# Optimization experiments

Hardware: AMD Instinct MI355X
Metric: run time of the kernel (lower is better)

Reference implementation:

```python
import jax, jax.numpy as jnp
from jax import lax

D_MODEL = 1024
BATCH = 32
SEQ = 2048
DEPTH = 2

GRID_W = 64
Q_BLOCK = 128
ROPE_THETA = 10000.0
NORM_EPS = 1e-6
MLA_HEADS = 8
MLA_Q_RANK = 384
MLA_KV_RANK = 256
MLA_NOPE_DIM = 64
MLA_ROPE_DIM = 32
MLA_V_DIM = 64
MLA_QK_DIM = MLA_NOPE_DIM + MLA_ROPE_DIM
MLA_OUT = MLA_HEADS * MLA_V_DIM
GQA_Q_HEADS = 8
GQA_KV_HEADS = 2
GQA_GROUP = GQA_Q_HEADS // GQA_KV_HEADS
GQA_HEAD_DIM = 64
GQA_OUT = GQA_Q_HEADS * GQA_HEAD_DIM
N_BRANCHES = 2
D_FF = 2816
N_MOD = 9
IN_SIZES = (MLA_Q_RANK, MLA_KV_RANK, MLA_ROPE_DIM,
            GQA_Q_HEADS * GQA_HEAD_DIM, GQA_KV_HEADS * GQA_HEAD_DIM, GQA_KV_HEADS * GQA_HEAD_DIM,
            N_BRANCHES * D_MODEL)
D_IN = sum(IN_SIZES)


def _rmsnorm(x, g):
    x32 = x.astype(jnp.float32)
    y = x32 * lax.rsqrt(jnp.mean(x32 * x32, axis=-1, keepdims=True) + NORM_EPS)
    return (y * g.astype(jnp.float32)).astype(x.dtype)


def _split_cols(z, sizes):
    out, start = [], 0
    for s in sizes:
        out.append(z[..., start:start + s])
        start += s
    return out


def _rope_tables(pos, dim):
    inv = ROPE_THETA ** (-jnp.arange(0, dim, 2, dtype=jnp.float32) / dim)
    ang = pos.astype(jnp.float32)[:, None] * inv[None, :]
    return jnp.cos(ang), jnp.sin(ang)


def _apply_rope(x, cos, sin):
    x32 = x.astype(jnp.float32)
    x1, x2 = jnp.split(x32, 2, axis=-1)
    c = cos[None, :, None, :]
    s = sin[None, :, None, :]
    return jnp.concatenate([x1 * c - x2 * s, x2 * c + x1 * s], axis=-1).astype(x.dtype)


def _axial_rope(x, row_cs, col_cs):
    half = x.shape[-1] // 2
    return jnp.concatenate([_apply_rope(x[..., :half], *row_cs),
                            _apply_rope(x[..., half:], *col_cs)], axis=-1)


def _block_attention(q, k, v, scale):
    B, S, Hk, G, Dq = q.shape
    nb = S // Q_BLOCK
    qb = q.reshape(B, nb, Q_BLOCK, Hk, G, Dq).transpose(1, 0, 2, 3, 4, 5)

    def one_block(q_blk):
        s = jnp.einsum('bqhgd,bshd->bhgqs', q_blk, k, preferred_element_type=jnp.float32) * scale
        p = jax.nn.softmax(s, axis=-1).astype(v.dtype)
        return jnp.einsum('bhgqs,bshd->bqhgd', p, v)

    o = lax.map(one_block, qb)
    return o.transpose(1, 0, 2, 3, 4, 5).reshape(B, S, Hk * G * v.shape[-1])


def _swiglu(x, w_in, w_out):
    a, b = jnp.split(x @ w_in, 2, axis=-1)
    return (jax.nn.silu(a) * b) @ w_out


def _modulate(xn, shift, scale):
    return xn * (1.0 + scale) + shift


def _mla(z_q, z_kv, z_kr, q_a_norm, w_uq, kv_a_norm, w_ukv, qk_q_norm, qk_k_norm, pos_cs):
    B, S, _ = z_q.shape
    q = (_rmsnorm(z_q, q_a_norm) @ w_uq).reshape(B, S, MLA_HEADS, MLA_QK_DIM)
    kv = (_rmsnorm(z_kv, kv_a_norm) @ w_ukv).reshape(B, S, MLA_HEADS, MLA_NOPE_DIM + MLA_V_DIM)
    k_nope, v = kv[..., :MLA_NOPE_DIM], kv[..., MLA_NOPE_DIM:]
    k_pe = jnp.broadcast_to(z_kr[:, :, None, :], (B, S, MLA_HEADS, MLA_ROPE_DIM))
    k = jnp.concatenate([k_nope, k_pe], axis=-1)
    q = _rmsnorm(q, qk_q_norm)
    k = _rmsnorm(k, qk_k_norm)
    q = jnp.concatenate([q[..., :MLA_NOPE_DIM], _apply_rope(q[..., MLA_NOPE_DIM:], *pos_cs)], axis=-1)
    k = jnp.concatenate([k[..., :MLA_NOPE_DIM], _apply_rope(k[..., MLA_NOPE_DIM:], *pos_cs)], axis=-1)
    return _block_attention(q[:, :, :, None, :], k, v, MLA_QK_DIM ** -0.5)


def _gqa_axial(z_q, z_k, z_v, q_norm, k_norm, row_cs, col_cs):
    B, S, _ = z_q.shape
    q = _rmsnorm(z_q.reshape(B, S, GQA_Q_HEADS, GQA_HEAD_DIM), q_norm)
    k = _rmsnorm(z_k.reshape(B, S, GQA_KV_HEADS, GQA_HEAD_DIM), k_norm)
    v = z_v.reshape(B, S, GQA_KV_HEADS, GQA_HEAD_DIM)
    q = _axial_rope(q, row_cs, col_cs).reshape(B, S, GQA_KV_HEADS, GQA_GROUP, GQA_HEAD_DIM)
    k = _axial_rope(k, row_cs, col_cs)
    return _block_attention(q, k, v, GQA_HEAD_DIM ** -0.5)


def setup_inputs(seed: int = 0) -> dict:
    key = jax.random.key(seed)
    ks = jax.random.split(key, 24)
    f32 = jnp.float32

    def w(k, shape, fan_in):
        return jax.random.normal(k, shape, f32) * (fan_in ** -0.5)

    def gain(k, shape):
        return 1.0 + 0.02 * jax.random.normal(k, shape, f32)

    L = DEPTH
    return {
        'x': jax.random.normal(ks[0], (BATCH, SEQ, D_MODEL), f32),
        'c': jax.random.normal(ks[1], (BATCH, D_MODEL), f32),
        'w_ada': w(ks[2], (L, D_MODEL, N_MOD * D_MODEL), D_MODEL),
        'b_ada': 0.02 * jax.random.normal(ks[3], (L, N_MOD * D_MODEL), f32),
        'norm_ffn1': gain(ks[4], (L, D_MODEL)),
        'w_ffn1_in': w(ks[5], (L, D_MODEL, 2 * D_FF), D_MODEL),
        'w_ffn1_out': w(ks[6], (L, D_FF, D_MODEL), D_FF),
        'norm_mix': gain(ks[7], (L, D_MODEL)),
        'w_in': w(ks[8], (L, D_MODEL, D_IN), D_MODEL),
        'mla_q_a_norm': gain(ks[9], (L, MLA_Q_RANK)),
        'mla_w_uq': w(ks[10], (L, MLA_Q_RANK, MLA_HEADS * MLA_QK_DIM), MLA_Q_RANK),
        'mla_kv_a_norm': gain(ks[11], (L, MLA_KV_RANK)),
        'mla_w_ukv': w(ks[12], (L, MLA_KV_RANK, MLA_HEADS * (MLA_NOPE_DIM + MLA_V_DIM)), MLA_KV_RANK),
        'mla_qk_q_norm': gain(ks[13], (L, MLA_QK_DIM)),
        'mla_qk_k_norm': gain(ks[14], (L, MLA_QK_DIM)),
        'gqa_q_norm': gain(ks[15], (L, GQA_HEAD_DIM)),
        'gqa_k_norm': gain(ks[16], (L, GQA_HEAD_DIM)),
        'w_branch_mla': w(ks[17], (L, MLA_OUT, D_MODEL), MLA_OUT),
        'w_branch_gqa': w(ks[18], (L, GQA_OUT, D_MODEL), GQA_OUT),
        'w_out': w(ks[19], (L, D_MODEL, D_MODEL), D_MODEL),
        'norm_ffn2': gain(ks[20], (L, D_MODEL)),
        'w_ffn2_in': w(ks[21], (L, D_MODEL, 2 * D_FF), D_MODEL),
        'w_ffn2_out': w(ks[22], (L, D_FF, D_MODEL), D_FF),
    }


def reference(x, c, w_ada, b_ada, norm_ffn1, w_ffn1_in, w_ffn1_out, norm_mix, w_in,
              mla_q_a_norm, mla_w_uq, mla_kv_a_norm, mla_w_ukv, mla_qk_q_norm, mla_qk_k_norm,
              gqa_q_norm, gqa_k_norm, w_branch_mla, w_branch_gqa, w_out,
              norm_ffn2, w_ffn2_in, w_ffn2_out):
    B, S, D = x.shape
    rows = S // GRID_W
    t = jnp.arange(S)
    row = jnp.repeat(jnp.arange(rows), GRID_W)
    col = jnp.tile(jnp.arange(GRID_W), rows)
    pos_cs = _rope_tables(t, MLA_ROPE_DIM)
    row_cs = _rope_tables(row, GQA_HEAD_DIM // 2)
    col_cs = _rope_tables(col, GQA_HEAD_DIM // 2)
    c_act = jax.nn.silu(c)

    h = x
    for l in range(DEPTH):
        mod = (c_act @ w_ada[l] + b_ada[l]).reshape(B, N_MOD, 1, D)
        sh1, sc1, g1, sh2, sc2, g2, sh3, sc3, g3 = [mod[:, i] for i in range(N_MOD)]

        u = _modulate(_rmsnorm(h, norm_ffn1[l]), sh1, sc1)
        h = h + 0.5 * g1 * _swiglu(u, w_ffn1_in[l], w_ffn1_out[l])

        u = _modulate(_rmsnorm(h, norm_mix[l]), sh2, sc2)
        z_q, z_kv, z_kr, z_gq, z_gk, z_gv, z_gate = _split_cols(u @ w_in[l], IN_SIZES)
        o_mla = _mla(z_q, z_kv, z_kr, mla_q_a_norm[l], mla_w_uq[l], mla_kv_a_norm[l], mla_w_ukv[l],
                     mla_qk_q_norm[l], mla_qk_k_norm[l], pos_cs)
        o_gqa = _gqa_axial(z_gq, z_gk, z_gv, gqa_q_norm[l], gqa_k_norm[l], row_cs, col_cs)
        gate_mla, gate_gqa = jnp.split(jax.nn.sigmoid(z_gate), N_BRANCHES, axis=-1)
        merged = gate_mla * (o_mla @ w_branch_mla[l]) + gate_gqa * (o_gqa @ w_branch_gqa[l])
        h = h + g2 * (merged @ w_out[l])

        u = _modulate(_rmsnorm(h, norm_ffn2[l]), sh3, sc3)
        h = h + 0.5 * g3 * _swiglu(u, w_ffn2_in[l], w_ffn2_out[l])
    return h
```

## Files before the change

kernel.hip:

```cpp
#include <hip/hip_runtime.h>
#include <hip/hip_cooperative_groups.h>
#include <cstdio>
#include <cstdint>
namespace cg = cooperative_groups;

namespace pg8 {
#define PG8_LAS __attribute__((address_space(3)))
#define PG8_GAS __attribute__((address_space(1)))
typedef unsigned short bf16_t;
typedef short bf16x8 __attribute__((ext_vector_type(8)));
typedef float f32x4 __attribute__((ext_vector_type(4)));
typedef unsigned u32x4 __attribute__((ext_vector_type(4)));
constexpr int BM = 256, BK = 64, HALF = 128, HTB = HALF * BK * 2  , STAGE_BYTES = 8 * HTB, NXCD = 8, WGM = 8;

__host__ __device__ __forceinline__ int lds_byte(int r, int c) { const int st = (r >> 4) * 2 + (c >> 5), rr = r & 15, cc = c & 31, ob = rr * 64 + cc * 2; return st * 1024 + (ob ^ (((ob >> 9) & 1) << 5)); }
__host__ __device__ __forceinline__ void stage_rc(int b, int& R, int& C) { const int st = b / 1024, sb = b % 1024, swz = sb ^ (((sb >> 9) & 1) << 5); R = (st >> 1) * 16 + swz / 64; C = (st & 1) * 32 + (swz % 64) / 2; }
__host__ __device__ __forceinline__ int perm32(int rho) { const int n = rho >> 4, i = rho & 15; return 8 * (i >> 2) + 4 * n + (i & 3); }

struct Unit { int pm, pn; };
struct Gemm { const bf16_t* A; const bf16_t* Bt; int M, N, K, lda; };

struct StaticOrder {
    int nM, nN, nwg, G, c, rev;
    __host__ __device__ void init(int M, int N, int G_, int c_, int rev_ = 0) { nM = M / BM; nN = N / BM; nwg = nM * nN; G = G_; c = c_; rev = rev_; }
// ... 342 lines not shown
        case 6: K = 512; Nd = 1024; Ns = 1024; off = 13402112; in_idx = 18; break;
        case 7: K = 1024; Nd = 1024; Ns = 1024; off = 13926400; in_idx = 19; break;
        case 8: K = 1024; Nd = 5632; Ns = 5632; off = 14974976; in_idx = 21; break;
        default: K = 2816; Nd = 1024; Ns = 1024; off = 20742144; in_idx = 22; break;
    }
}
__device__ __forceinline__ int mat_items(int mat) {
    switch (mat) { case 0: case 8: return 2816; case 1: case 9: return 1408; case 2: return 1792; case 3: return 144; case 4: return 128; case 5: case 6: return 256; default: return 512; }
}
constexpr int ITEMS_PER_LAYER = 2816 + 1408 + 1792 + 144 + 128 + 256 + 256 + 512 + 2816 + 1408;

__device__ __forceinline__ void cvt_item(const float* W, int K, int Ns, int src0, const float* gain, float cscale, bf16* WT, int n0, int k0, LAS float* scr, int lane) {
    float v_[32];
#pragma unroll
    for (int i = 0; i < 32; ++i) {
        const int kk = 2 * i + (lane >> 5);
        v_[i] = 0.f;
        if (src0 >= 0) v_[i] = W[(size_t)(k0 + kk) * Ns + src0 + (lane & 31)];
    }
#pragma unroll
    for (int i = 0; i < 32; ++i) {
        const int kk = 2 * i + (lane >> 5);
        float v = v_[i] * cscale;
        if (gain) v *= gain[k0 + kk];
        scr[kk * 33 + (lane & 31)] = v;
    }
    asm volatile("s_waitcnt lgkmcnt(0)" ::: "memory");
    const int c = lane & 7;
#pragma unroll
    for (int j = 0; j < 4; ++j) {
        const int n = (lane >> 3) + 8 * j; const LAS float* s = scr + (8 * c) * 33 + n;
        v4u o; o.x = pk2(s[0 * 33], s[1 * 33]); o.y = pk2(s[2 * 33], s[3 * 33]); o.z = pk2(s[4 * 33], s[5 * 33]); o.w = pk2(s[6 * 33], s[7 * 33]);
        *(v4u*)(WT + (size_t)(n0 + n) * K + k0 + 8 * c) = o;
    }
    asm volatile("s_waitcnt lgkmcnt(0)" ::: "memory");
}

struct Args { const float* in[23]; float* out; unsigned char* ws; int pad[2]; };
__device__ __forceinline__ const float* in_sel(const Args& a, int idx) {
    switch (idx) {
        case 5: return uni(a.in[5]); case 6: return uni(a.in[6]); case 8: return uni(a.in[8]); case 9: return uni(a.in[9]); case 10: return uni(a.in[10]); case 11: return uni(a.in[11]); case 12: return uni(a.in[12]);
        case 17: return uni(a.in[17]); case 18: return uni(a.in[18]); case 19: return uni(a.in[19]); case 21: return uni(a.in[21]); default: return uni(a.in[22]);
    }
}
__device__ __forceinline__ void p0_prologue(Frame& F, const Args& A, unsigned char* ws) {
    LAS float* scr = (LAS float*)(F.lds + F.wave * 16384);
    const int gw = F.vcu * NWAVES + F.wave, NGW = F.G * NWAVES;
    bf16* WT = (bf16*)(ws + WS_WT);
    for (int it = gw; it < DEPTH * ITEMS_PER_LAYER; it += NGW) {
        const int l = it / ITEMS_PER_LAYER; int r = it % ITEMS_PER_LAYER; int mat = 0;
        for (;;) { const int n = mat_items(mat); if (r < n) break; r -= n; ++mat; }
        int K, Nd, Ns, in_idx, gain_idx; size_t off; mat_info(mat, K, Nd, Ns, off, in_idx, gain_idx);
        const int nblk = Nd / 32, kb = r / nblk, nb = r % nblk, n0 = nb * 32, k0 = kb * 64;
        int src0 = n0; float cscale = 1.0f;
        if (mat == 0 || mat == 8) { const int pn = n0 >> 8, rr = n0 & 255, bj = rr >> 7, cc = rr & 127; src0 = bj * FF + 128 * pn + cc; cscale = bj == 0 ? 1.4426950408889634f : 0.6931471805599453f; }
        else if (mat == 2) { src0 = (n0 < 2048) ? 1440 + n0 : (n0 < 2816) ? 672 + (n0 - 2048) : (n0 < 3488) ? (n0 - 2816) : -1; if (n0 < 2048) cscale = 1.4426950408889634f; }
        const float* W = in_sel(A, in_idx) + (size_t)l * K * Ns;
        const float* gain = gain_idx >= 0 ? in_sel(A, gain_idx) + (size_t)l * K : nullptr;
        cvt_item(W, K, Ns, src0, gain, cscale, WT + (size_t)l * LW + off, n0, k0, scr, F.lane);
    }
    {
        f32x2* CS = (f32x2*)(ws + WS_CS);
        for (int idx = (F.vcu * NTHR + F.tid); idx < 2048 * 16; idx += F.G * NTHR) {
            const int pos = idx >> 4, i = idx & 15;
            const float inv = exp2f(-(float)i * (13.287712379549449f / 16.0f));
            const float ang = (float)pos * inv;
            const double rev = (double)ang * 0.15915494309189535;
            const float fr = (float)(rev - __builtin_rint(rev));
            CS[idx] = (f32x2){__builtin_amdgcn_cosf(fr), __builtin_amdgcn_sinf(fr)};
        }
    }
    __syncthreads();
    {
        LAS float* cs = (LAS float*)F.lds;
        const float* c = uni(A.in[1]);
        float* mod = (float*)(ws + WS_MOD);
        for (int it = F.vcu; it < DEPTH * (NMODC / 64); it += F.G) {
            for (int idx = F.tid; idx < 32 * 1024; idx += NTHR) { const int k = idx >> 5, b = idx & 31; const float v = c[b * 1024 + k]; cs[idx] = v / (1.0f + __expf(-v)); }
            __syncthreads();
            const int l = it / (NMODC / 64), jb = it % (NMODC / 64), col = jb * 64 + F.lane;
            const float* w = uni(A.in[2]) + (size_t)l * 1024 * NMODC + col;
            float acc[32];
#pragma unroll
            for (int b = 0; b < 32; ++b) acc[b] = 0.f;
            const int kbeg = F.wave * 128;
#pragma unroll 4
            for (int k = kbeg; k < kbeg + 128; ++k) {
                const float wv = w[(size_t)k * NMODC];
                const LAS f32x4* cr = (const LAS f32x4*)(cs + k * 32);
#pragma unroll
                for (int b4 = 0; b4 < 8; ++b4) { const f32x4 cv = cr[b4]; acc[4 * b4] += cv[0] * wv; acc[4 * b4 + 1] += cv[1] * wv; acc[4 * b4 + 2] += cv[2] * wv; acc[4 * b4 + 3] += cv[3] * wv; }
            }
            __syncthreads();
            LAS float* red = (LAS float*)F.lds;
#pragma unroll
            for (int b = 0; b < 32; ++b) red[(F.wave * 32 + b) * 64 + F.lane] = acc[b];
            __syncthreads();
#pragma unroll
            for (int q = 0; q < 4; ++q) {
                const int idx = F.tid + NTHR * q, b = idx >> 6, cc = idx & 63;
                float sum = uni(A.in[3])[(size_t)l * NMODC + jb * 64 + cc];
#pragma unroll
                for (int wv = 0; wv < 8; ++wv) sum += red[(wv * 32 + b) * 64 + cc];
                mod[((size_t)l * 32 + b) * NMODC + jb * 64 + cc] = sum;
            }
            __syncthreads();
        }
    }
}

template <int CTRL> __device__ __forceinline__ float dppf(float v) { return __builtin_bit_cast(float, __builtin_amdgcn_update_dpp(0, __builtin_bit_cast(int, v), CTRL, 0xF, 0xF, true)); }
__device__ __forceinline__ float row8_sum(float v) { v += dppf<0xB1>(v); v += dppf<0x4E>(v); v += dppf<0x141>(v); return v; }
__device__ __forceinline__ float row16_sum(float v) { v = row8_sum(v); v += dppf<0x140>(v); return v; }
__device__ __forceinline__ f32x4 ld4bf(const bf16* p) { const v2u w = *(const GASP v2u*)p; return (f32x4){__uint_as_float(w.x << 16), __uint_as_float(w.x & 0xffff0000u), __uint_as_float(w.y << 16), __uint_as_float(w.y & 0xffff0000u)}; }
__device__ __forceinline__ f32x4 up4(v2u w) { return (f32x4){__uint_as_float(w.x << 16), __uint_as_float(w.x & 0xffff0000u), __uint_as_float(w.y << 16), __uint_as_float(w.y & 0xffff0000u)}; }
__device__ __forceinline__ v2u pk4(f32x4 v) { v2u w; w.x = pk2(v[0], v[1]); w.y = pk2(v[2], v[3]); return w; }
__device__ __forceinline__ float dot4(f32x4 x) { return (x[0] * x[0] + x[1] * x[1]) + (x[2] * x[2] + x[3] * x[3]); }
__device__ __forceinline__ f32x4 rope4(f32x4 y, f32x4 cA, f32x4 cB, bool hi) {
    f32x4 p; p[0] = __shfl_xor(y[0], 4); p[1] = __shfl_xor(y[1], 4); p[2] = __shfl_xor(y[2], 4); p[3] = __shfl_xor(y[3], 4);
    if (!hi) p = -p;
    return (f32x4){y[0] * cA[0] + p[0] * cA[1], y[1] * cA[2] + p[1] * cA[3], y[2] * cB[0] + p[2] * cB[1], y[3] * cB[2] + p[3] * cB[3]};
}

__device__ __forceinline__ void norm_phase(Frame& F, const void* h, int h_bf, const float* gain, const float* sh, const float* sc, bf16* U) {
    const int lw = F.xr * NWAVES + F.wave, NLW = F.nx * NWAVES;
    for (int lb = lw; lb < 256; lb += NLW) {
        const int blk = 256 * F.xid + lb;
        const int m0 = blk * 32, b = m0 >> 11;
        f32x4 A[4], B[4];
#pragma unroll
        for (int j = 0; j < 4; ++j) {
            const int col = 256 * j + 4 * F.lane;
            A[j] = *(const GASP f32x4*)(gain + col) * (*(const GASP f32x4*)(sc + (size_t)b * NMODC + col) + 1.0f);
            B[j] = *(const GASP f32x4*)(sh + (size_t)b * NMODC + col);
        }
#pragma unroll 4
        for (int r = 0; r < 32; ++r) {
            const int m = m0 + r;
            f32x4 v[4]; float s = 0.f;
            if (h_bf) {
                const bf16* xr = (const bf16*)h + (size_t)m * DM + 4 * F.lane;
#pragma unroll
                for (int j = 0; j < 4; ++j) { v[j] = ld4bf(xr + 256 * j); s += dot4(v[j]); }
            } else {
                const f32x4* xr = (const f32x4*)((const float*)h + (size_t)m * DM) + F.lane;
#pragma unroll
                for (int j = 0; j < 4; ++j) { v[j] = *(const GASP f32x4*)(xr + 64 * j); s += dot4(v[j]); }
            }
            s = row16_sum(s); s += __shfl_xor(s, 16); s += __shfl_xor(s, 32);
            const float rstd = rsqrtf(s * (1.f / DM) + EPS);
            v2u* o8 = (v2u*)(U + (size_t)m * DM) + F.lane;
#pragma unroll
            for (int j = 0; j < 4; ++j) *(GASP v2u*)(o8 + 64 * j) = pk4(v[j] * rstd * A[j] + B[j]);
        }
    }
}

__device__ __forceinline__ void pp1_phase(Frame& F, unsigned char* ws, const bf16* ZG, const bf16* ZM, const float* gqn, const float* gkn) {
    float* RSQ = (float*)(ws + WS_RSQ); float* RSKV = (float*)(ws + WS_RSKV);
    bf16* QG = (bf16*)(ws + WS_QG); bf16* KG = (bf16*)(ws + WS_KG); bf16* VTG = (bf16*)(ws + WS_VTG);
    const float* CS = (const float*)(ws + WS_CS);
    const int lane = F.lane, a = lane & 15;
    const f32x4 gq4 = *(const GASP f32x4*)(gqn + 4 * a), gk4 = *(const GASP f32x4*)(gkn + 4 * a);
    const bool hi = (a & 4) != 0;
    LAS bf16* stage = (LAS bf16*)F.lds;
    for (int lc = F.xr; lc < 64; lc += F.nx) {
        const int ch = 64 * F.xid + lc;
        const int lr0 = ch * 64, bl = lr0 >> 11, s0 = lr0 & 2047;
#pragma unroll 1
        for (int i0 = 0; i0 < 8; i0 += 4) {
            v2u zq0[4], zq1[4], zkv[4], rw[4][3]; f32x4 cAa[4], cBa[4];
#pragma unroll
            for (int u = 0; u < 4; ++u) {
                const int tk = F.wave * 8 + i0 + u, lr = lr0 + tk, s = s0 + tk;
                const bf16* zg = ZG + (size_t)lr * 768; const bf16* zm = ZM + (size_t)lr * 768;
                zq0[u] = *(const GASP v2u*)(zm + 4 * lane); zq1[u] = (v2u){0u, 0u}; if (lane < 32) zq1[u] = *(const GASP v2u*)(zm + 256 + 4 * lane);
                zkv[u] = *(const GASP v2u*)(zm + 384 + 4 * lane);
                const int pos = (a < 8) ? (s >> 6) : (s & 63);
                cAa[u] = *(const GASP f32x4*)(CS + (pos * 16 + 4 * (a & 3)) * 2); cBa[u] = *(const GASP f32x4*)(CS + (pos * 16 + 4 * (a & 3)) * 2 + 4);
#pragma unroll
                for (int j = 0; j < 3; ++j) rw[u][j] = *(const GASP v2u*)(zg + 256 * j + 4 * lane);
            }
            asm volatile("" ::: "memory");
#pragma unroll
            for (int u = 0; u < 4; ++u) {
                const int tk = F.wave * 8 + i0 + u, lr = lr0 + tk;
                float ss = wave_sum(dot4(up4(zq0[u])) + dot4(up4(zq1[u]))); if (lane == 0) RSQ[lr] = rsqrtf(ss * (1.f / 384.f) + EPS);
                ss = wave_sum(dot4(up4(zkv[u]))); if (lane == 0) RSKV[lr] = rsqrtf(ss * (1.f / 256.f) + EPS);
#pragma unroll
                for (int j = 0; j < 3; ++j) {
                    const v2u raw = rw[u][j];
                    const f32x4 x = up4(raw);
                    const float q = row16_sum(dot4(x));
                    const float r = rsqrtf(q * (1.f / 64.f) + EPS);
                    const f32x4 o = rope4(x * r * (j < 2 ? gq4 : gk4), cAa[u], cBa[u], hi);
                    if (j < 2) *(GASP v2u*)(QG + (size_t)lr * 512 + 256 * j + 4 * lane) = pk4(o * QS_G);
                    else if (lane < 32) *(GASP v2u*)(KG + (size_t)lr * 128 + 4 * lane) = pk4(o);
                    else *(LAS v2u*)(stage + tk * 132 + 4 * (lane - 32)) = raw;
                }
            }
            asm volatile("" ::: "memory");
        }
        __syncthreads();
#pragma unroll
        for (int jj = 0; jj < 2; ++jj) {
            const int it = F.tid + 512 * jj, hd = it >> 3, cc = it & 7;
            unsigned e[8];
#pragma unroll
            for (int j = 0; j < 8; ++j) e[j] = stage[(8 * cc + j) * 132 + hd];
            v4u o; o.x = e[0] | (e[1] << 16); o.y = e[2] | (e[3] << 16); o.z = e[4] | (e[5] << 16); o.w = e[6] | (e[7] << 16);
            *(GASP v4u*)(VTG + ((size_t)(bl * 128 + hd)) * 2048 + s0 + 8 * cc) = o;
        }
        __syncthreads();
    }
}

__device__ __forceinline__ void pp2_phase(Frame& F, unsigned char* ws, const bf16* QRAW, const bf16* KVRAW, const bf16* ZM, const float* gqn, const float* gkn) {
    bf16* QM = (bf16*)(ws + WS_QM); bf16* KM = (bf16*)(ws + WS_KM); bf16* VTM = (bf16*)(ws + WS_VTM);
    const float* CS = (const float*)(ws + WS_CS);
    const int lane = F.lane, a = lane & 15, hh = lane >> 4, a8 = lane & 7, h8 = lane >> 3;
    const f32x4 g0q = *(const GASP f32x4*)(gqn + 4 * a), g1q = *(const GASP f32x4*)(gqn + 64 + 4 * a8), g0k = *(const GASP f32x4*)(gkn + 4 * a), g1k = *(const GASP f32x4*)(gkn + 64 + 4 * a8);
    const bool hi = (a8 & 4) != 0;
    LAS bf16* stage = (LAS bf16*)F.lds;
    for (int lc = F.xr; lc < 64; lc += F.nx) {
        const int ch = 64 * F.xid + lc;
        const int lr0 = ch * 64, bl = lr0 >> 11, s0 = lr0 & 2047;
#pragma unroll 1
        for (int i0 = 0; i0 < 8; i0 += 4) {
            v2u xrw[4], xnw[4][2], krw[4], knw[4][2], vw[4][2]; f32x4 cAa[4], cBa[4];
#pragma unroll
            for (int u = 0; u < 4; ++u) {
                const int tk = F.wave * 8 + i0 + u, lr = lr0 + tk, s = s0 + tk;
                const bf16* qr = QRAW + (size_t)lr * 768; const bf16* kvr = KVRAW + (size_t)lr * 1024; const bf16* zm = ZM + (size_t)lr * 768;
                cAa[u] = *(const GASP f32x4*)(CS + (s * 16 + 4 * (a8 & 3)) * 2); cBa[u] = *(const GASP f32x4*)(CS + (s * 16 + 4 * (a8 & 3)) * 2 + 4);
                xrw[u] = *(const GASP v2u*)(qr + 96 * h8 + 64 + 4 * a8);
                krw[u] = *(const GASP v2u*)(zm + 640 + 4 * a8);
#pragma unroll
                for (int p = 0; p < 2; ++p) {
                    xnw[u][p] = *(const GASP v2u*)(qr + 96 * (4 * p + hh) + 4 * a);
                    knw[u][p] = *(const GASP v2u*)(kvr + 128 * (4 * p + hh) + 4 * a);
                    vw[u][p] = *(const GASP v2u*)(kvr + 128 * (4 * p + hh) + 64 + 4 * a);
                }
            }
            asm volatile("" ::: "memory");
#pragma unroll
            for (int u = 0; u < 4; ++u) {
                const int tk = F.wave * 8 + i0 + u, lr = lr0 + tk;
                const f32x4 cA = cAa[u], cB = cBa[u];
                {
                    const f32x4 xr = up4(xrw[u]);
                    const float ssr = row8_sum(dot4(xr));
                    float rp[2];
#pragma unroll
                    for (int p = 0; p < 2; ++p) {
                        const f32x4 xn = up4(xnw[u][p]);
                        const float ssn = row16_sum(dot4(xn));
                        const float ssrh = __shfl(ssr, 32 * p + 8 * hh);
                        const float r = rsqrtf((ssn + ssrh) * (1.f / 96.f) + EPS); rp[p] = r;
                        *(GASP v2u*)(QM + (size_t)lr * 768 + 96 * (4 * p + hh) + 4 * a) = pk4(xn * g0q * (r * QS_M));
                    }
                    const float r0 = __shfl(rp[0], 16 * (h8 & 3)), r1 = __shfl(rp[1], 16 * (h8 & 3));
                    const float rr = (h8 < 4) ? r0 : r1;
                    const f32x4 o = rope4(xr * g1q * rr, cA, cB, hi);
                    *(GASP v2u*)(QM + (size_t)lr * 768 + 96 * h8 + 64 + 4 * a8) = pk4(o * QS_M);
                }
                {
                    const f32x4 kr = up4(krw[u]);
                    const float sspe = row8_sum(dot4(kr));
                    float rp[2];
#pragma unroll
                    for (int p = 0; p < 2; ++p) {
                        const f32x4 xn = up4(knw[u][p]);
                        const float ssn = row16_sum(dot4(xn));
                        const float r = rsqrtf((ssn + sspe) * (1.f / 96.f) + EPS); rp[p] = r;
                        *(GASP v2u*)(KM + (size_t)lr * 768 + 96 * (4 * p + hh) + 4 * a) = pk4(xn * g0k * r);
                        *(LAS v2u*)(stage + tk * 516 + 64 * (4 * p + hh) + 4 * a) = vw[u][p];
                    }
                    const float r0 = __shfl(rp[0], 16 * (h8 & 3)), r1 = __shfl(rp[1], 16 * (h8 & 3));
                    const float rr = (h8 < 4) ? r0 : r1;
                    const f32x4 o = rope4(kr * g1k * rr, cA, cB, hi);
                    *(GASP v2u*)(KM + (size_t)lr * 768 + 96 * h8 + 64 + 4 * a8) = pk4(o);
                }
            }
            asm volatile("" ::: "memory");
        }
        __syncthreads();
#pragma unroll 2
        for (int jj = 0; jj < 8; ++jj) {
            const int it = F.tid + 512 * jj, hd = it >> 3, cc = it & 7;
            unsigned e[8];
#pragma unroll
            for (int j = 0; j < 8; ++j) e[j] = stage[(8 * cc + j) * 516 + hd];
            v4u o; o.x = e[0] | (e[1] << 16); o.y = e[2] | (e[3] << 16); o.z = e[4] | (e[5] << 16); o.w = e[6] | (e[7] << 16);
            *(GASP v4u*)(VTM + ((size_t)(bl * 512 + hd)) * 2048 + s0 + 8 * cc) = o;
        }
        __syncthreads();
    }
}

typedef __bf16 bf16x2_t __attribute__((ext_vector_type(2)));
__device__ __forceinline__ unsigned cvtpk(float lo, float hi) { const f32x2 v = {lo, hi}; const bf16x2_t b = __builtin_convertvector(v, bf16x2_t); return __builtin_bit_cast(unsigned, b); }
#define ATT_BAR() asm volatile("s_waitcnt lgkmcnt(0)\n\ts_barrier" ::: "memory")
template <int DQ>
__device__ __forceinline__ void attn_unit(LAS unsigned char* lds, const bf16* Qp, int ldq, const bf16* Kp, int ldk, const bf16* Vtp, bf16* Op, int tid, int lane, int wave) {
    constexpr int KP = DQ * 2 + 16, VP = 144, KBUF = 64 * KP, VBUF = 64 * VP, ND = DQ / 16, KCH = DQ / 8, NKC = 64 * KCH, NT = SEQ / 64;
    constexpr bool K2 = NKC > 512;
    constexpr float THR = 8.0f;
    const int q = lane & 31, hi = lane >> 5;
    bf16x8 qf[ND];
#pragma unroll
    for (int d0 = 0; d0 < ND; ++d0) qf[d0] = *(const GASP bf16x8*)(Qp + (size_t)(wave * 32 + q) * ldq + d0 * 16 + hi * 8);
    const int kr0 = tid / KCH, kc0 = tid % KCH, kr1 = (tid + 512) / KCH, kc1 = (tid + 512) % KCH;
    const bool k1v = K2 && (tid + 512 < NKC);
    const unsigned kg0 = (unsigned)(kr0 * ldk + kc0 * 8) * 2u;
    const unsigned kg1 = (unsigned)((k1v ? kr1 : 0) * ldk + (k1v ? kc1 : 0) * 8) * 2u;
    const int vd = tid >> 3, vc = tid & 7;
    const unsigned vg = (unsigned)(vd * 2048 + vc * 8) * 2u;
    const int ks0 = kr0 * KP + kc0 * 16, ks1 = kr1 * KP + kc1 * 16, vs = 2 * KBUF + vd * VP + vc * 16;
    const int pq = (q & 0x13) | ((q & 4) << 1) | ((q & 8) >> 1);
    const int ka = pq * KP + hi * 16, va = 2 * KBUF + q * VP + hi * 16;
#define LOADK(R, tile) do { const char* kt_ = (const char*)(Kp + (size_t)(tile) * 64 * ldk); R##_k0 = *(const GASP v4u*)(kt_ + kg0); if (K2) { if (k1v) R##_k1 = *(const GASP v4u*)(kt_ + kg1); } } while (0)
#define LOADV(R, tile) do { R##_v = *(const GASP v4u*)((const char*)(Vtp + (tile) * 64) + vg); } while (0)
#define STOREK(R, buf) do { *(LAS v4u*)(lds + (buf) * KBUF + ks0) = R##_k0; if (K2) { if (k1v) *(LAS v4u*)(lds + (buf) * KBUF + ks1) = R##_k1; } } while (0)
#define STOREV(R, buf) do { *(LAS v4u*)(lds + (buf) * VBUF + vs) = R##_v; } while (0)
#define QKT(S0, S1, buf, C0, C1) do { const LAS unsigned char* Kb_ = lds + (buf) * KBUF + ka; \
        _Pragma("unroll") for (int d0 = 0; d0 < ND; ++d0) { \
            const bf16x8 a0_ = *(const LAS bf16x8*)(Kb_ + d0 * 32), a1_ = *(const LAS bf16x8*)(Kb_ + 32 * KP + d0 * 32); \
            S0 = __builtin_amdgcn_mfma_f32_32x32x16_bf16(a0_, qf[d0], d0 == 0 ? C0 : S0, 0, 0, 0); \
            S1 = __builtin_amdgcn_mfma_f32_32x32x16_bf16(a1_, qf[d0], d0 == 0 ? C1 : S1, 0, 0, 0); } } while (0)
#define PVT(buf) do { const LAS unsigned char* Vb_ = lds + (buf) * VBUF + va; \
        _Pragma("unroll") for (int jj = 0; jj < 4; ++jj) { \
            const bf16x8 v0_ = *(const LAS bf16x8*)(Vb_ + jj * 32), v1_ = *(const LAS bf16x8*)(Vb_ + 32 * VP + jj * 32); \
            const bf16x8 pf_ = __builtin_bit_cast(bf16x8, pw[jj]); \
            o0 = __builtin_amdgcn_mfma_f32_32x32x16_bf16(v0_, pf_, o0, 0, 0, 0); \
            o1 = __builtin_amdgcn_mfma_f32_32x32x16_bf16(v1_, pf_, o1, 0, 0, 0); } } while (0)
    v4u a_k0, a_k1 = (v4u){0u, 0u, 0u, 0u}, a_v, b_k0, b_k1 = (v4u){0u, 0u, 0u, 0u}, b_v;
    LOADK(a, 0); LOADK(b, 1); LOADV(a, 0);
    STOREK(a, 0); STOREK(b, 1); STOREV(a, 1);
    LOADK(a, 2); LOADK(b, 3); LOADV(b, 1);
    ATT_BAR();
    f32x16 zero16, sc0, sc1, sn0, sn1, o0, o1, negm;
#pragma unroll
    for (int r = 0; r < 16; ++r) { zero16[r] = 0.f; o0[r] = 0.f; o1[r] = 0.f; }
    QKT(sc0, sc1, 0, zero16, zero16);
    float l_run = 0.f;
    {
        float mx = fmaxf(sc0[0], sc1[0]);
#pragma unroll
        for (int r = 1; r < 16; ++r) mx = fmaxf(mx, fmaxf(sc0[r], sc1[r]));
        mx = fmaxf(mx, __shfl_xor(mx, 32));
#pragma unroll
        for (int r = 0; r < 16; ++r) { sc0[r] -= mx; sc1[r] -= mx; negm[r] = -mx; }
    }
    v4u pw[4];
#pragma unroll
    for (int jj = 0; jj < 4; ++jj) pw[jj] = (v4u){0u, 0u, 0u, 0u};
#define FRAG_ADDR(i, BQ, BP) (((i) < 2 * ND) ? (lds + (BQ) * KBUF + ka + ((i) & 1) * 32 * KP + ((i) >> 1) * 32) \
                                             : (lds + (BP) * VBUF + va + (((i) - 2 * ND) & 1) * 32 * VP + (((i) - 2 * ND) >> 1) * 32))
#define SLICE(k, SC0, SC1, PW) do { \
        float e0_, e1_; \
        if ((k) < 8) { e0_ = __builtin_amdgcn_exp2f(SC0[2 * (k)]); e1_ = __builtin_amdgcn_exp2f(SC0[2 * (k) + 1]); } \
        else { e0_ = __builtin_amdgcn_exp2f(SC1[2 * (k) - 16]); e1_ = __builtin_amdgcn_exp2f(SC1[2 * (k) - 15]); } \
        lsA_ += e0_; lsB_ += e1_; \
        unsigned w_ = cvtpk(e0_, e1_); asm volatile("" : "+v"(w_), "+v"(lsA_), "+v"(lsB_)); PW[(k) >> 2][(k) & 3] = w_; \
    } while (0)
#define STAGE(t, R, BQ, BP, BS, PR, PW, SC0, SC1, SN0, SN1) do { \
        constexpr int NQ_ = 2 * ND, NM_ = NQ_ + 8; \
        constexpr int FD_ = 3, FR_ = FD_ + 1, SL0_ = 3;     \
        bf16x8 fr_[FR_]; \
        _Pragma("unroll") for (int i = 0; i < FD_; ++i) fr_[i] = *(const LAS bf16x8*)FRAG_ADDR(i, BQ, BP); \
        float lsA_ = 0.f, lsB_ = 0.f, mx_ = -INFINITY; \
        _Pragma("unroll") for (int k = 0; k < SL0_; ++k) { SLICE(k, SC0, SC1, PW); } \
        __builtin_amdgcn_sched_barrier(0); \
        _Pragma("unroll") for (int i = 0; i < NM_; ++i) { \
            if (i + FD_ < NM_) fr_[(i + FD_) % FR_] = *(const LAS bf16x8*)FRAG_ADDR(i + FD_, BQ, BP); \
            if (i < NQ_) { \
                const int d0_ = i >> 1; \
                if ((i & 1) == 0) SN0 = __builtin_amdgcn_mfma_f32_32x32x16_bf16(fr_[i % FR_], qf[d0_], d0_ == 0 ? negm : SN0, 0, 0, 0); \
                else              SN1 = __builtin_amdgcn_mfma_f32_32x32x16_bf16(fr_[i % FR_], qf[d0_], d0_ == 0 ? negm : SN1, 0, 0, 0); \
            } else { \
                const int j_ = i - NQ_; const bf16x8 pf_ = __builtin_bit_cast(bf16x8, PR[j_ >> 1]); \
                if ((j_ & 1) == 0) o0 = __builtin_amdgcn_mfma_f32_32x32x16_bf16(fr_[i % FR_], pf_, o0, 0, 0, 0); \
                else               o1 = __builtin_amdgcn_mfma_f32_32x32x16_bf16(fr_[i % FR_], pf_, o1, 0, 0, 0); \
            } \
            if (i + SL0_ < 16) { SLICE(i + SL0_, SC0, SC1, PW); }                  \
            if (i >= NM_ - 6) { \
                _Pragma("unroll") for (int r = 3 * (i - (NM_ - 6)); r < 3 * (i - (NM_ - 6)) + 3; ++r) if (r < 16) mx_ = fmaxf(fmaxf(mx_, SN0[r]), SN1[r]); \
                asm volatile("" : "+v"(mx_)); \
            } \
            if (i == 13) { STOREK(R, BS); }                    \
            if (i == 14) { STOREV(R, BS); } \
            if (i == 15) { const int tk_ = ((t) + 4 < NT) ? (t) + 4 : NT - 1, tv_ = ((t) + 2 < NT) ? (t) + 2 : NT - 1; LOADK(R, tk_); LOADV(R, tv_); } \
            __builtin_amdgcn_sched_barrier(0); \
        } \
        l_run = l_run * al_pend + (lsA_ + lsB_); \
        ATT_BAR(); \
        if (pend) { _Pragma("unroll") for (int r = 0; r < 16; ++r) { o0[r] *= al_pend; o1[r] *= al_pend; } } \
        pend = false; al_pend = 1.0f; \
        if (__any(mx_ > THR)) { \
            const float rm_ = fmaxf(mx_, __shfl_xor(mx_, 32)); \
            const float dl_ = fmaxf(rm_, 0.f); \
            al_pend = __builtin_amdgcn_exp2f(-dl_); pend = true; \
            _Pragma("unroll") for (int r = 0; r < 16; ++r) { SN0[r] -= dl_; SN1[r] -= dl_; negm[r] -= dl_; } \
        } \
    } while (0)
    float al_pend = 1.0f; bool pend = false;
    v4u pw2[4];
    for (int t = 0; t < NT; t += 2) {
        STAGE(t, a, 1, 1, 0, pw, pw2, sc0, sc1, sn0, sn1);
        STAGE(t + 1, b, 0, 0, 1, pw2, pw, sn0, sn1, sc0, sc1);
    }
#undef FRAG_ADDR
#undef SLICE
    PVT(1);
    l_run += __shfl_xor(l_run, 32);
    const float inv = __builtin_amdgcn_rcpf(l_run);
    bf16* orow = Op + (size_t)(wave * 32 + q) * 512 + 4 * hi;
#pragma unroll
    for (int a = 0; a < 4; ++a) {
        v2u w0, w1;
        w0.x = cvtpk(o0[4 * a] * inv, o0[4 * a + 1] * inv); w0.y = cvtpk(o0[4 * a + 2] * inv, o0[4 * a + 3] * inv);
        w1.x = cvtpk(o1[4 * a] * inv, o1[4 * a + 1] * inv); w1.y = cvtpk(o1[4 * a + 2] * inv, o1[4 * a + 3] * inv);
        *(GASP v2u*)(orow + 8 * a) = w0; *(GASP v2u*)(orow + 32 + 8 * a) = w1;
    }
    ATT_BAR();
#undef LOADK
#undef LOADV
#undef STOREK
#undef STOREV
#undef QKT
#undef PVT
#undef STAGE
}

__device__ __forceinline__ void attn_phase(Frame& F, unsigned char* ws) {
    const bf16* QM = (const bf16*)(ws + WS_QM); const bf16* KM = (const bf16*)(ws + WS_KM); const bf16* VTM = (const bf16*)(ws + WS_VTM); bf16* OM = (bf16*)(ws + WS_OM);
    const bf16* QG = (const bf16*)(ws + WS_QG); const bf16* KG = (const bf16*)(ws + WS_KG); const bf16* VTG = (const bf16*)(ws + WS_VTG); bf16* OG = (bf16*)(ws + WS_OG);
    constexpr int NU = 16 * 8 * 8;
    for (int lu = F.xr; lu < 256; lu += F.nx) {
        const int U = (lu < 128) ? (2 * F.xid) * 64 + lu : NU + (2 * F.xid) * 64 + (lu - 128);
        int tid_ = F.tid; asm volatile("" : "+v"(tid_));
        const int lane_ = tid_ & 63, wave_ = __builtin_amdgcn_readfirstlane(tid_ >> 6);
        if (U < NU) {
            const int qb = U & 7, h = (U >> 3) & 7, bl = U >> 6;
            const size_t r0 = (size_t)bl * 2048;
            attn_unit<96>(F.lds, QM + (r0 + qb * 256) * 768 + h * 96, 768, KM + r0 * 768 + h * 96, 768, VTM + (size_t)((bl * 8 + h) * 64) * 2048, OM + (r0 + qb * 256) * 512 + h * 64, tid_, lane_, wave_);
        } else {
            const int u = U - NU, qb = u & 7, hq = (u >> 3) & 7, bl = u >> 6, kvh = hq >> 2;
            const size_t r0 = (size_t)bl * 2048;
            attn_unit<64>(F.lds, QG + (r0 + qb * 256) * 512 + hq * 64, 512, KG + r0 * 128 + kvh * 64, 128, VTG + (size_t)((bl * 2 + kvh) * 64) * 2048, OG + (r0 + qb * 256) * 512 + hq * 64, tid_, lane_, wave_);
        }
    }
}

typedef __attribute__((address_space(1))) unsigned gu32;
#define XB_TMO      128
#define XB_XCNT(j)  (256  + 64 * (j))
#define XB_XSUB(j)  (1280 + 64 * (j))
#define XB_XGEN(j)  (2304 + 64 * (j))
#define XB_TOP      3328
#define XB_TOPGEN   3392
#define XCD_BAR_WORDS 3456
#define XB_SPIN_CAP (1u << 18)

__device__ __forceinline__ unsigned xb_ld(unsigned* p)              { return __hip_atomic_load(p, __ATOMIC_RELAXED, __HIP_MEMORY_SCOPE_AGENT); }
__device__ __forceinline__ unsigned xb_add(unsigned* p, unsigned v) { return __hip_atomic_fetch_add(p, v, __ATOMIC_RELAXED, __HIP_MEMORY_SCOPE_AGENT); }
__device__ __forceinline__ unsigned xb_xcc_id() { return (unsigned)__builtin_amdgcn_s_getreg((3 << 11) | 20) & 0xFu; }
#define XB_SPIN(cond, bar) do { unsigned _sp = 0; while (cond) { __builtin_amdgcn_s_sleep(1); \
    if ((++_sp & 255u) == 0u) { if (xb_ld(&(bar)[XB_TMO])) break; if (_sp > XB_SPIN_CAP) { atomicAdd(&(bar)[XB_TMO], 1u); break; } } } } while (0)

struct XcdBarrier {
    unsigned* bar; unsigned x;
    volatile LAS unsigned* st;
};

__device__ __forceinline__ XcdBarrier xcd_barrier_post(unsigned* bar, volatile LAS unsigned* st) {
    XcdBarrier b; b.bar = bar; b.x = xb_xcc_id(); b.st = st;
    if (threadIdx.x == 0) (void)xb_add(&bar[XB_XCNT(b.x)], 1u);
    return b;
}
__device__ __forceinline__ void xcd_barrier_complete(unsigned* bar, unsigned x, unsigned& nloc, unsigned& nx) {
    const unsigned G = gridDim.x * gridDim.y * gridDim.z;
    unsigned sum, cnt, mine, sp = 0u;
    for (;;) {
        sum = 0u; cnt = 0u; mine = 0u;
#pragma unroll
        for (unsigned j = 0; j < 16; ++j) { const unsigned c = xb_ld(&bar[XB_XCNT(j)]); sum += c; cnt += (c > 0u) ? 1u : 0u; mine = (j == x) ? c : mine; }
        if (sum == G) break;
        __builtin_amdgcn_s_sleep(1);
        if ((++sp & 255u) == 0u) { if (xb_ld(&bar[XB_TMO])) break; if (sp > XB_SPIN_CAP) { atomicAdd(&bar[XB_TMO], 1u); break; } }
    }
    nloc = mine > 0u ? mine : 1u; nx = cnt > 0u ? cnt : 1u;
}

__device__ __forceinline__ void xcd_barrier(const XcdBarrier& b) {
    asm volatile("s_waitcnt vmcnt(0)" ::: "memory");
    __syncthreads();
    if (threadIdx.x == 0) {
        unsigned* bar = b.bar;
        __builtin_amdgcn_s_waitcnt(0);
        unsigned nloc = b.st[0], nx = b.st[1];
        if (nloc == 0u) { xcd_barrier_complete(bar, b.x, nloc, nx); b.st[0] = nloc; b.st[1] = nx; }
        const unsigned old = xb_add(&bar[XB_XSUB(b.x)], 1u);
        const unsigned gen = old / nloc;
        if (old + 1u == (gen + 1u) * nloc) {
            __builtin_amdgcn_fence(__ATOMIC_RELEASE, "agent");
            asm volatile("s_waitcnt vmcnt(0)" ::: "memory");
            const unsigned og = xb_add(&bar[XB_TOP], 1u);
            const unsigned tg = og / nx;
            if (og + 1u == (tg + 1u) * nx) xb_add(&bar[XB_TOPGEN], 1u);
            else XB_SPIN(xb_ld(&bar[XB_TOPGEN]) == tg, bar);
            __builtin_amdgcn_fence(__ATOMIC_ACQUIRE, "agent");
            xb_add(&bar[XB_XGEN(b.x)], 1u);
            asm volatile("s_waitcnt vmcnt(0)" ::: "memory");
        } else {
            XB_SPIN(xb_ld(&bar[XB_XGEN(b.x)]) == gen, bar);
            __builtin_amdgcn_fence(__ATOMIC_ACQUIRE, "agent");
            asm volatile("s_waitcnt vmcnt(0)" ::: "memory");
        }
    }
    __syncthreads();
}

#define LB_SUB(j) (XCD_BAR_WORDS + 64 * (j))
#define LB_GEN(j) (XCD_BAR_WORDS + 512 + 64 * (j))
__device__ __forceinline__ void xcd_local_barrier(unsigned* bar, unsigned x, unsigned nx) {
    asm volatile("s_waitcnt vmcnt(0)" ::: "memory");
    __syncthreads();
    if (threadIdx.x == 0) {
        const unsigned old = xb_add(&bar[LB_SUB(x)], 1u);
        const unsigned gen = old / nx;
        if (old + 1u == (gen + 1u) * nx) xb_add(&bar[LB_GEN(x)], 1u);
        else XB_SPIN(xb_ld(&bar[LB_GEN(x)]) == gen, bar);
        __builtin_amdgcn_fence(__ATOMIC_ACQUIRE, "agent");
        asm volatile("s_waitcnt vmcnt(0)" ::: "memory");
    }
    __syncthreads();
}

template <class Epi>
__device__ __forceinline__ void run_gemm(Frame& F, const bf16* A, int lda, const bf16* Bt, int pm0, int LP, int N, int K, const Epi& E, int rev = 0) {
    pg8::Gemm g{A, Bt, TOK, N, K, lda}; pg8::XcdOrder S; S.init(pm0, LP, N, F.xr, F.nx, rev);
    pg8::gemm_phase<Epi, pg8::XcdOrder, true, true>(F.lds, g, S, E, F.tid);
}

constexpr int STEPS_PER_LAYER = 21, NSTEPS = 1 + DEPTH * STEPS_PER_LAYER;

__global__ void __launch_bounds__(NTHR, 2) fwd_megakernel(Args args) {
    extern __shared__ __attribute__((aligned(16))) unsigned char lds_raw[];
    cg::grid_group grid = cg::this_grid();
    const Args* ap = (const Args*)__builtin_amdgcn_kernarg_segment_ptr();
    volatile LAS unsigned* bst = (volatile LAS unsigned*)((LAS unsigned char*)lds_raw + 131072 + 64);
    if (threadIdx.x < 8) bst[threadIdx.x] = 0u;
    __syncthreads();
    for (int step = 0; step < NSTEPS; ++step) {
        asm volatile("" : "+s"(ap));
        const Args& args_ = *ap;
        Frame F;
        F.lds = (LAS unsigned char*)lds_raw;
        { int t_ = threadIdx.x; asm volatile("" : "+v"(t_)); F.tid = t_; }
        F.lane = F.tid & 63; F.wave = __builtin_amdgcn_readfirstlane(F.tid >> 6);
        { int b_ = blockIdx.x, g_ = gridDim.x; asm volatile("" : "+s"(b_), "+s"(g_)); F.bx = b_; F.G = g_; }
        F.vcu = (F.G % 8 == 0) ? (F.bx % 8) * (F.G / 8) + F.bx / 8 : F.bx;
        const bool local_ok = __builtin_amdgcn_readfirstlane(bst[4]) != 0u;
        if (local_ok) { F.xid = __builtin_amdgcn_readfirstlane(bst[2]); F.xr = __builtin_amdgcn_readfirstlane(bst[3]); F.nx = __builtin_amdgcn_readfirstlane(bst[0]); }
        else { F.xid = F.bx % 8; F.xr = F.bx / 8; F.nx = (F.G - F.xid + 7) / 8; }
        unsigned char* ws = uni(args_.ws);
        float* out = uni(args_.out);
        bool chip_wide = false;
        if (step == 0) {
            if (F.bx == 0) for (int i = F.tid; i < XCD_BAR_WORDS + 1024; i += NTHR) ((unsigned*)(ws + WS_BAR))[i] = 0u;
            p0_prologue(F, args_, ws);
        } else {
            const int sidx = step - 1, l = sidx / STEPS_PER_LAYER, ps = sidx % STEPS_PER_LAYER;
            int kind, hf = 0;
            if (ps < 4) kind = ps; else if (ps < 18) { hf = (ps - 4) / 7; kind = 4 + (ps - 4) % 7; } else kind = 11 + (ps - 18);
            chip_wide = false;
            const float* modl = (const float*)(ws + WS_MOD) + (size_t)l * 32 * NMODC;
            const bf16* W = (const bf16*)(ws + WS_WT) + (size_t)l * LW;
#define U_ ((bf16*)(ws + WS_U))
#define HID_ ((bf16*)(ws + WS_HID))
            const size_t hlo = (size_t)4096 * F.xid, fro = hlo + (size_t)4096 * hf;
            unsigned char* arena = ws + WS_X + (size_t)F.xid * ARENA;
            bf16* Gh = (bf16*)(arena + AR_G) - hlo * 2048; bf16* ZGh = (bf16*)(arena + AR_ZG) - hlo * 768; bf16* ZMh = (bf16*)(arena + AR_ZM) - hlo * 768;
            bf16* QRh = (bf16*)(arena + AR_QRAW) - hlo * 768; bf16* KVh = (bf16*)(arena + AR_KVRAW) - hlo * 1024;
            const int pmF = 32 * F.xid, pmH = 32 * F.xid + 16 * hf;
            if (kind == 0 || kind == 3 || kind == 11) {
                const bool fromx = (kind == 0 && l == 0);
                const void* hin = fromx ? (const void*)uni(args_.in[0]) : (const void*)(ws + WS_H);
                const float* gain = (kind == 0 ? uni(args_.in[4]) : kind == 3 ? uni(args_.in[7]) : uni(args_.in[20])) + l * DM;
                const int mi = (kind == 0) ? 0 : (kind == 3) ? 3 : 6;
                norm_phase(F, hin, fromx ? 0 : 1, gain, modl + mi * DM, modl + (mi + 1) * DM, U_);
            } else if (kind == 1 || kind == 12) {
                pg8::EpiB<0> E{HID_, FF, nullptr, nullptr, nullptr, nullptr, 0};
                run_gemm(F, U_, DM, W + (kind == 1 ? (size_t)0 : (size_t)14974976), pmF, 32, 2 * FF, DM, E);
            } else if (kind == 2 || kind == 10 || kind == 13) {
                if (kind == 10) {
                    bf16* hh = (bf16*)(ws + WS_H);
                    pg8::EpiRes E{hh, hh, modl + 5 * DM, 1.0f, 0, 1, 1};
                    run_gemm(F, (const bf16*)(ws + WS_MG) - fro * 1024, 1024, W + 13926400, pmH, 16, DM, DM, E);
                } else {
                    const bool fromx = (kind == 2 && l == 0), last = (kind == 13 && l == DEPTH - 1);
                    const void* hin = fromx ? (const void*)uni(args_.in[0]) : (const void*)(ws + WS_H);
                    void* hout = last ? (void*)out : (void*)(ws + WS_H);
                    pg8::EpiRes E{hin, hout, modl + (kind == 2 ? 2 : 8) * DM, 0.5f, 0, fromx ? 0 : 1, last ? 0 : 1};
                    run_gemm(F, HID_, FF, W + (kind == 2 ? (size_t)5767168 : (size_t)20742144), pmF, 32, DM, FF, E, 1);
                }
            } else if (kind == 4) {
                pg8::EpiB<1> E{Gh - fro * 2048, 2048, ZGh - fro * 768, ZMh - fro * 768, nullptr, nullptr, 0};
                run_gemm(F, U_, DM, W + 8650752, pmH, 16, 3584, DM, E);
            } else if (kind == 5) {
                pp1_phase(F, ws, ZGh, ZMh, uni(args_.in[15]) + l * 64, uni(args_.in[16]) + l * 64);
            } else if (kind == 6) {
                for (int w = 0; w < 2; ++w) {
                    pg8::EpiB<2> E{(w == 0 ? QRh - fro * 768 : KVh - fro * 1024), w == 0 ? 768 : 1024, nullptr, nullptr, nullptr, (const float*)(ws + (w == 0 ? WS_RSQ : WS_RSKV)) - fro, 0};
                    run_gemm(F, ZMh - fro * 768 + (w == 0 ? 0 : 384), 768, W + (w == 0 ? (size_t)12320768 : (size_t)12615680), pmH, 16, w == 0 ? 768 : 1024, w == 0 ? 384 : 256, E);
                }
            } else if (kind == 7) {
                pp2_phase(F, ws, QRh, KVh, ZMh, uni(args_.in[13]) + l * 96, uni(args_.in[14]) + l * 96);
            } else if (kind == 8) {
                attn_phase(F, ws);
            } else if (kind == 9) {
                for (int w = 0; w < 2; ++w) {
                    pg8::EpiB<3> E{(bf16*)(ws + WS_MG) - fro * 1024, 1024, nullptr, nullptr, Gh - fro * 2048, nullptr, w};
                    run_gemm(F, (const bf16*)(ws + (w == 0 ? WS_OM : WS_OG)) - fro * 512, 512, W + (w == 0 ? (size_t)12877824 : (size_t)13402112), pmH, 16, DM, 512, E);
                }
            }
        }
        unsigned* barw = (unsigned*)(ws + WS_BAR);
        if (step == 0) {
            grid.sync();
            if (threadIdx.x == 0) { const unsigned x = xb_xcc_id(); bst[2] = x; bst[3] = xb_add(&barw[XB_XCNT(x)], 1u); }
            __syncthreads();
            XcdBarrier bar; bar.bar = barw; bar.x = xb_xcc_id(); bar.st = bst;
            xcd_barrier(bar);
            if (threadIdx.x == 0) {
                bool ok = true;
                for (unsigned j = 0; j < 16; ++j) { const unsigned c = xb_ld(&barw[XB_XCNT(j)]); ok = ok && ((j < 8) ? (c > 0u) : (c == 0u)); }
                bst[4] = (ok && xb_ld(&barw[XB_TMO]) == 0u) ? 1u : 0u;
            }
            __syncthreads();
        } else if (step + 1 < NSTEPS) {
            if (local_ok && !chip_wide) xcd_local_barrier(barw, (unsigned)F.xid, (unsigned)F.nx);
            else { XcdBarrier bar; bar.bar = barw; bar.x = xb_xcc_id(); bar.st = bst; xcd_barrier(bar); }
        }
    }
}

extern "C" void kernel_launch(void* const* d_in, const int* in_sizes, int n_in, void* d_out, int out_size, void* d_ws, size_t ws_size, hipStream_t stream) {
    static int grid = 0;
    if (grid == 0) {
        if (n_in != 23 || out_size != TOK * DM || ws_size < WS_END) { fprintf(stderr, "kernel_launch: unexpected shapes (n_in %d, out %d, ws %zu < %zu)\n", n_in, out_size, ws_size, (size_t)WS_END); grid = -1; return; }
        int dev = 0, cus = 0, per_cu = 0;
        hipGetDevice(&dev);
        hipDeviceGetAttribute(&cus, hipDeviceAttributeMultiprocessorCount, dev);
        hipFuncSetAttribute((const void*)fwd_megakernel, hipFuncAttributeMaxDynamicSharedMemorySize, LDS_BYTES);
        hipOccupancyMaxActiveBlocksPerMultiprocessor(&per_cu, (const void*)fwd_megakernel, NTHR, LDS_BYTES);
        if (per_cu < 1) per_cu = 1;
        grid = cus * per_cu;
        (void)hipGetLastError();
    }
    if (grid < 0) return;
    Args a{};
    for (int i = 0; i < 23; ++i) a.in[i] = (const float*)d_in[i];
    a.out = (float*)d_out; a.ws = (unsigned char*)d_ws;
    void* kargs[] = {&a};
    hipError_t e = hipLaunchCooperativeKernel((const void*)fwd_megakernel, dim3(grid), dim3(NTHR), kargs, LDS_BYTES, stream);
    if (e != hipSuccess) fprintf(stderr, "cooperative launch failed: %s (grid %d)\n", hipGetErrorString(e), grid);
}
```

Before: 8.476 ms.

## Prefetch next attention unit's Q, K and V tiles during current unit's epilogue

The attention phase becomes two per-branch loops (MLA, then GQA), each looping over its units inside one function. Near the end of each unit, the first K/V tiles and the Q fragments for the next unit are loaded into registers before the final PV step and output store. This hides the start-up global load latency of each unit behind the current unit's tail. It raises register pressure and reloads the same unit's data when it is the last one.

Measured after the change: 8.405 ms. About the same (-0.8%).

```diff
diff --git a/kernel.hip b/kernel.hip
--- a/kernel.hip
+++ b/kernel.hip
@@ -668,14 +668,28 @@
 __device__ __forceinline__ unsigned cvtpk(float lo, float hi) { const f32x2 v = {lo, hi}; const bf16x2_t b = __builtin_convertvector(v, bf16x2_t); return __builtin_bit_cast(unsigned, b); }
 #define ATT_BAR() asm volatile("s_waitcnt lgkmcnt(0)\n\ts_barrier" ::: "memory")
 template <int DQ>
-__device__ __forceinline__ void attn_unit(LAS unsigned char* lds, const bf16* Qp, int ldq, const bf16* Kp, int ldk, const bf16* Vtp, bf16* Op, int tid, int lane, int wave) {
+__device__ __forceinline__ void attn_branch(Frame& F, const bf16* Qb, int ldq, int qhs, const bf16* Kb, int ldk, int khs, int kvshift, const bf16* Vtb, int nkv, bf16* Ob) {
+    LAS unsigned char* lds = F.lds;
+    int tid = F.tid; asm volatile("" : "+v"(tid));
+    const int lane = tid & 63, wave = __builtin_amdgcn_readfirstlane(tid >> 6);
     constexpr int KP = DQ * 2 + 16, VP = 144, KBUF = 64 * KP, VBUF = 64 * VP, ND = DQ / 16, KCH = DQ / 8, NKC = 64 * KCH, NT = SEQ / 64;
     constexpr bool K2 = NKC > 512;
     constexpr float THR = 8.0f;
     const int q = lane & 31, hi = lane >> 5;
     bf16x8 qf[ND];
-#pragma unroll
-    for (int d0 = 0; d0 < ND; ++d0) qf[d0] = *(const GASP bf16x8*)(Qp + (size_t)(wave * 32 + q) * ldq + d0 * 16 + hi * 8);
+    v4u a_k0, a_k1 = (v4u){0u, 0u, 0u, 0u}, a_v, b_k0, b_k1 = (v4u){0u, 0u, 0u, 0u}, b_v;
+    bool first = true;
+    for (int lu = F.xr; lu < 128; lu += F.nx) {
+    const int ln_ = (lu + F.nx < 128) ? lu + F.nx : lu;
+    const int bl_ = 2 * F.xid + (lu >> 6), h_ = (lu >> 3) & 7, qb_ = lu & 7, bln_ = 2 * F.xid + (ln_ >> 6), hn_ = (ln_ >> 3) & 7, qbn_ = ln_ & 7;
+    const bf16* Qp = Qb + ((size_t)bl_ * 2048 + qb_ * 256) * ldq + h_ * qhs; const bf16* Kp = Kb + (size_t)bl_ * 2048 * ldk + (h_ >> kvshift) * khs;
+    const bf16* Vtp = Vtb + (size_t)((bl_ * nkv + (h_ >> kvshift)) * 64) * 2048; bf16* Op = Ob + ((size_t)bl_ * 2048 + qb_ * 256) * 512 + h_ * 64;
+    const bf16* Qp_n = Qb + ((size_t)bln_ * 2048 + qbn_ * 256) * ldq + hn_ * qhs; const bf16* Kp_n = Kb + (size_t)bln_ * 2048 * ldk + (hn_ >> kvshift) * khs;
+    const bf16* Vtp_n = Vtb + (size_t)((bln_ * nkv + (hn_ >> kvshift)) * 64) * 2048;
+    if (first) {
+#pragma unroll
+        for (int d0 = 0; d0 < ND; ++d0) qf[d0] = *(const GASP bf16x8*)(Qp + (size_t)(wave * 32 + q) * ldq + d0 * 16 + hi * 8);
+    }
     const int kr0 = tid / KCH, kc0 = tid % KCH, kr1 = (tid + 512) / KCH, kc1 = (tid + 512) % KCH;
     const bool k1v = K2 && (tid + 512 < NKC);
     const unsigned kg0 = (unsigned)(kr0 * ldk + kc0 * 8) * 2u;
@@ -700,8 +714,7 @@
             const bf16x8 pf_ = __builtin_bit_cast(bf16x8, pw[jj]); \
             o0 = __builtin_amdgcn_mfma_f32_32x32x16_bf16(v0_, pf_, o0, 0, 0, 0); \
             o1 = __builtin_amdgcn_mfma_f32_32x32x16_bf16(v1_, pf_, o1, 0, 0, 0); } } while (0)
-    v4u a_k0, a_k1 = (v4u){0u, 0u, 0u, 0u}, a_v, b_k0, b_k1 = (v4u){0u, 0u, 0u, 0u}, b_v;
-    LOADK(a, 0); LOADK(b, 1); LOADV(a, 0);
+    if (first) { LOADK(a, 0); LOADK(b, 1); LOADV(a, 0); }
     STOREK(a, 0); STOREK(b, 1); STOREV(a, 1);
     LOADK(a, 2); LOADK(b, 3); LOADV(b, 1);
     ATT_BAR();
@@ -778,6 +791,14 @@
     }
 #undef FRAG_ADDR
 #undef SLICE
+    {
+        const char* kn_ = (const char*)Kp_n;
+        a_k0 = *(const GASP v4u*)(kn_ + kg0); b_k0 = *(const GASP v4u*)(kn_ + (size_t)64 * ldk * 2 + kg0);
+        if (K2) { if (k1v) { a_k1 = *(const GASP v4u*)(kn_ + kg1); b_k1 = *(const GASP v4u*)(kn_ + (size_t)64 * ldk * 2 + kg1); } }
+        a_v = *(const GASP v4u*)((const char*)Vtp_n + vg);
+#pragma unroll
+        for (int d0 = 0; d0 < ND; ++d0) qf[d0] = *(const GASP bf16x8*)(Qp_n + (size_t)(wave * 32 + q) * ldq + d0 * 16 + hi * 8);
+    }
     PVT(1);
     l_run += __shfl_xor(l_run, 32);
     const float inv = __builtin_amdgcn_rcpf(l_run);
@@ -790,6 +811,8 @@
         *(GASP v2u*)(orow + 8 * a) = w0; *(GASP v2u*)(orow + 32 + 8 * a) = w1;
     }
     ATT_BAR();
+    first = false;
+    }
 #undef LOADK
 #undef LOADV
 #undef STOREK
@@ -800,23 +823,8 @@
 }
 
 __device__ __forceinline__ void attn_phase(Frame& F, unsigned char* ws) {
-    const bf16* QM = (const bf16*)(ws + WS_QM); const bf16* KM = (const bf16*)(ws + WS_KM); const bf16* VTM = (const bf16*)(ws + WS_VTM); bf16* OM = (bf16*)(ws + WS_OM);
-    const bf16* QG = (const bf16*)(ws + WS_QG); const bf16* KG = (const bf16*)(ws + WS_KG); const bf16* VTG = (const bf16*)(ws + WS_VTG); bf16* OG = (bf16*)(ws + WS_OG);
-    constexpr int NU = 16 * 8 * 8;
-    for (int lu = F.xr; lu < 256; lu += F.nx) {
-        const int U = (lu < 128) ? (2 * F.xid) * 64 + lu : NU + (2 * F.xid) * 64 + (lu - 128);
-        int tid_ = F.tid; asm volatile("" : "+v"(tid_));
-        const int lane_ = tid_ & 63, wave_ = __builtin_amdgcn_readfirstlane(tid_ >> 6);
-        if (U < NU) {
-            const int qb = U & 7, h = (U >> 3) & 7, bl = U >> 6;
-            const size_t r0 = (size_t)bl * 2048;
-            attn_unit<96>(F.lds, QM + (r0 + qb * 256) * 768 + h * 96, 768, KM + r0 * 768 + h * 96, 768, VTM + (size_t)((bl * 8 + h) * 64) * 2048, OM + (r0 + qb * 256) * 512 + h * 64, tid_, lane_, wave_);
-        } else {
-            const int u = U - NU, qb = u & 7, hq = (u >> 3) & 7, bl = u >> 6, kvh = hq >> 2;
-            const size_t r0 = (size_t)bl * 2048;
-            attn_unit<64>(F.lds, QG + (r0 + qb * 256) * 512 + hq * 64, 512, KG + r0 * 128 + kvh * 64, 128, VTG + (size_t)((bl * 2 + kvh) * 64) * 2048, OG + (r0 + qb * 256) * 512 + hq * 64, tid_, lane_, wave_);
-        }
-    }
+    attn_branch<96>(F, (const bf16*)(ws + WS_QM), 768, 96, (const bf16*)(ws + WS_KM), 768, 96, 0, (const bf16*)(ws + WS_VTM), 8, (bf16*)(ws + WS_OM));
+    attn_branch<64>(F, (const bf16*)(ws + WS_QG), 512, 64, (const bf16*)(ws + WS_KG), 128, 64, 2, (const bf16*)(ws + WS_VTG), 2, (bf16*)(ws + WS_OG));
 }
 
 typedef __attribute__((address_space(1))) unsigned gu32;
```
